# Optimization experiments

Hardware: AMD Instinct MI355X
Metric: run time of the kernel (lower is better)

Reference implementation:

```python
import math
import jax, jax.numpy as jnp
from jax import lax
import numpy as np

D_MODEL = 1024
BATCH = 4
SEQ = 4096
DEPTH = 2
DEC_BATCH = 8
DEC_SEQ = 64
PAST_LEN = 1024

CHUNK = 64
DA_HEADS = 4
DA_HEAD_DIM = 64
DA_VDIM = 2 * DA_HEAD_DIM
DA_WIDTH = DA_HEADS * DA_VDIM
ML_HEADS = 4
ML_HEAD_DIM = 64
ML_WIDTH = ML_HEADS * ML_HEAD_DIM
ML_CONV = 4
CM_GROUPS = 4
CM_WIDTH = 256
CM_GROUP_DIM = CM_WIDTH // CM_GROUPS
CM_CHUNK = 128
MIX_WIDTH = DA_WIDTH + ML_WIDTH + CM_WIDTH
SPLIT_SIZES = (DA_WIDTH, DA_WIDTH, DA_WIDTH, ML_WIDTH, ML_WIDTH, ML_WIDTH, ML_HEADS, ML_HEADS, CM_WIDTH, CM_WIDTH)
IN_WIDTH = sum(SPLIT_SIZES)
PEER_HEADS = 8
PEER_KEYS = 128
PEER_EXPERTS = PEER_KEYS * PEER_KEYS
PEER_QDIM = 256
PEER_HALF = PEER_QDIM // 2
PEER_TOPK = 16
PEER_BLOCK = 128
REL_BUCKETS = 32
REL_MAX_DIST = 128
QBLOCK = 128
EPS = 1e-6
NEG_INF = -1e30


def rmsnorm(x, g):
    xf = x.astype(jnp.float32)
    y = xf * lax.rsqrt(jnp.mean(xf * xf, axis=-1, keepdims=True) + EPS)
    return (y * g.astype(jnp.float32)).astype(x.dtype)


def split_proj(p):
    offs = [int(o) for o in np.cumsum(SPLIT_SIZES)[:-1]]
    return jnp.split(p, offs, axis=-1)


def rel_bucket(rel):
    half = REL_BUCKETS // 2
    max_exact = half // 2
    ret = jnp.where(rel > 0, half, 0)
    n = jnp.abs(rel)
    nf = jnp.maximum(n, 1).astype(jnp.float32)
    large = max_exact + (jnp.log(nf / max_exact) / math.log(REL_MAX_DIST / max_exact)
                         * (half - max_exact)).astype(jnp.int32)
    large = jnp.minimum(large, half - 1)
    return ret + jnp.where(n < max_exact, n, large)


def rel_bias(q_pos, k_pos, table):
    b = rel_bucket(k_pos[None, :] - q_pos[:, None])
    return jnp.transpose(table[b], (2, 0, 1)).astype(jnp.float32)


def diff_weights(q, k, bias, mask, lam):
    s = jnp.einsum('bqhcd,bkhcd->bhcqk', q, k).astype(jnp.float32) * (DA_HEAD_DIM ** -0.5)
    s = s + bias[None, :, None]
    if mask is not None:
        s = jnp.where(mask, s, NEG_INF)
    p = jax.nn.softmax(s, axis=-1)
    return p[:, :, 0] - lam * p[:, :, 1]


def diff_attention_prompt(q, k, v, rel_table, lam):
    B, S = q.shape[0], q.shape[1]
    nb = S // QBLOCK
    kk = k.reshape(B, S, DA_HEADS, 2, DA_HEAD_DIM)
    k_pos = jnp.arange(S)
    qb = jnp.moveaxis(q.reshape(B, nb, QBLOCK, DA_HEADS, 2, DA_HEAD_DIM), 1, 0)

    def block(args):
        qi, bi = args
        q_pos = bi * QBLOCK + jnp.arange(QBLOCK)
        mask = (k_pos[None, :] // CHUNK) <= (q_pos[:, None] // CHUNK)
        a = diff_weights(qi, kk, rel_bias(q_pos, k_pos, rel_table), mask, lam)
        return jnp.einsum('bhqk,bkhv->bqhv', a.astype(v.dtype), v)

    o = lax.map(block, (qb, jnp.arange(nb)))
    return jnp.moveaxis(o, 0, 1).reshape(B, S, DA_HEADS, DA_VDIM)


def diff_attention_step(q, k_all, v_all, rel_table, lam, past_len):
    B, L = q.shape[0], q.shape[1]
    K = k_all.shape[1]
    kk = k_all.reshape(B, K, DA_HEADS, 2, DA_HEAD_DIM)
    q_pos = past_len + jnp.arange(L)
    k_pos = jnp.arange(K)
    a = diff_weights(q, kk, rel_bias(q_pos, k_pos, rel_table), None, lam)
    return jnp.einsum('bhqk,bkhv->bqhv', a.astype(v_all.dtype), v_all)


def causal_conv(x, prev, w, b):
    L = x.shape[1]
    xp = jnp.concatenate([prev, x], axis=1)
    y = b
    for i in range(ML_CONV):
        y = y + xp[:, i:i + L] * w[i]
    return y, xp[:, xp.shape[1] - (ML_CONV - 1):]


def mlstm_chunk(state, inp):
    C, n, m = state
    q, k, v, ig, lf = inp
    L = q.shape[2]
    F = jnp.cumsum(lf, axis=-1)
    causal = jnp.tril(jnp.ones((L, L), dtype=bool))
    D = jnp.where(causal, F[..., :, None] - F[..., None, :] + ig[..., None, :], NEG_INF)
    inter = F + m[..., None]
    m_t = jnp.maximum(inter, jnp.max(D, axis=-1))
    Sw = jnp.einsum('bhtd,bhsd->bhts', q, k) * jnp.exp(D - m_t[..., None])
    iw = jnp.exp(inter - m_t)
    num = jnp.einsum('bhts,bhsv->bhtv', Sw, v) + iw[..., None] * jnp.einsum('bhtd,bhdv->bhtv', q, C)
    den = jnp.sum(Sw, axis=-1) + iw * jnp.einsum('bhtd,bhd->bht', q, n)
    h = num / jnp.maximum(jnp.abs(den), jnp.exp(-m_t))[..., None]
    FL = F[..., -1]
    tail = FL[..., None] - F + ig
    m_new = jnp.maximum(FL + m, jnp.max(tail, axis=-1))
    wc = jnp.exp(FL + m - m_new)
    ws = jnp.exp(tail - m_new[..., None])
    C_new = wc[..., None, None] * C + jnp.einsum('bhs,bhsd,bhsv->bhdv', ws, k, v)
    n_new = wc[..., None] * n + jnp.einsum('bhs,bhsd->bhd', ws, k)
    return (C_new, n_new, m_new), h


def peer(x2d, w_q, sub_keys, u_tab, v_tab):
    T = x2d.shape[0]
    Tp = ((T + PEER_BLOCK - 1) // PEER_BLOCK) * PEER_BLOCK
    xb = jnp.pad(x2d, ((0, Tp - T), (0, 0))).reshape(Tp // PEER_BLOCK, PEER_BLOCK, D_MODEL)
    keys = sub_keys.astype(jnp.float32)

    def block(xi):
        q = (xi @ w_q).astype(jnp.float32).reshape(PEER_BLOCK, PEER_HEADS, PEER_QDIM)
        q = q * lax.rsqrt(jnp.mean(q * q, axis=-1, keepdims=True) + EPS)
        q = q.reshape(PEER_BLOCK, PEER_HEADS, 2, PEER_HALF)
        s = jnp.einsum('thcd,hckd->thck', q, keys)
        v1, i1 = lax.top_k(s[:, :, 0], PEER_TOPK)
        v2, i2 = lax.top_k(s[:, :, 1], PEER_TOPK)
        cand = (v1[..., :, None] + v2[..., None, :]).reshape(PEER_BLOCK, PEER_HEADS, PEER_TOPK * PEER_TOPK)
        vs, ci = lax.top_k(cand, PEER_TOPK)
        e = (jnp.take_along_axis(i1, ci // PEER_TOPK, axis=-1) * PEER_KEYS
             + jnp.take_along_axis(i2, ci % PEER_TOPK, axis=-1))
        g = jax.nn.softmax(vs, axis=-1)
        act = jax.nn.gelu(jnp.einsum('thkd,td->thk', u_tab[e], xi).astype(jnp.float32), approximate=False)
        return jnp.einsum('thk,thkd->td', (g * act).astype(v_tab.dtype), v_tab[e])

    y = lax.map(block, xb).reshape(Tp, D_MODEL)
    return y[:T]


def layer(x, past, l, rel_table, norm1_g, w_in, da_lambda, da_subln_g, ml_conv_w, ml_conv_b,
          ml_wq, ml_wk, ml_gate_b, ml_norm_g, ml_skip, cm_norm_g, cm_ws, cm_b, w_out,
          norm2_g, peer_wq, peer_keys, peer_u, peer_v):
    B, L = x.shape[0], x.shape[1]
    f32 = jnp.float32
    lam_init = 0.8 - 0.6 * math.exp(-0.3 * l)
    xn = rmsnorm(x, norm1_g)
    qa, ka, va, mc, mv, mo, mi, mf, cu, cv = split_proj(xn @ w_in)

    q = qa.reshape(B, L, DA_HEADS, 2, DA_HEAD_DIM)
    k_rows = ka.reshape(B, L, DA_HEADS, 2 * DA_HEAD_DIM)
    v_rows = va.reshape(B, L, DA_HEADS, DA_VDIM)
    lp = da_lambda.astype(f32)
    lam = jnp.exp(jnp.sum(lp[0] * lp[1])) - jnp.exp(jnp.sum(lp[2] * lp[3])) + lam_init
    if past is None:
        o_da = diff_attention_prompt(q, k_rows, v_rows, rel_table, lam)
    else:
        past_k, past_v = past[0], past[1]
        k_all = jnp.concatenate([past_k, k_rows], axis=1)
        v_all = jnp.concatenate([past_v, v_rows], axis=1)
        o_da = diff_attention_step(q, k_all, v_all, rel_table, lam, past_k.shape[1])
    o_da = (rmsnorm(o_da, da_subln_g) * (1.0 - lam_init)).reshape(B, L, DA_WIDTH)

    prev = jnp.zeros((B, ML_CONV - 1, ML_WIDTH), x.dtype) if past is None else past[5]
    cc, conv_new = causal_conv(mc, prev, ml_conv_w, ml_conv_b)
    cc = jax.nn.silu(cc)
    cch = cc.reshape(B, L, ML_HEADS, ML_HEAD_DIM)
    qm = jnp.einsum('blhd,hde->bhle', cch, ml_wq).astype(f32)
    km = jnp.einsum('blhd,hde->bhle', cch, ml_wk).astype(f32) * (ML_HEAD_DIM ** -0.5)
    vm = jnp.transpose(mv.reshape(B, L, ML_HEADS, ML_HEAD_DIM), (0, 2, 1, 3)).astype(f32)
    ig = jnp.transpose((mi + ml_gate_b[0]).astype(f32), (0, 2, 1))
    lf = jax.nn.log_sigmoid(jnp.transpose((mf + ml_gate_b[1]).astype(f32), (0, 2, 1)))
    if past is None:
        nc = L // CHUNK
        state0 = (jnp.zeros((B, ML_HEADS, ML_HEAD_DIM, ML_HEAD_DIM), f32),
                  jnp.zeros((B, ML_HEADS, ML_HEAD_DIM), f32),
                  jnp.zeros((B, ML_HEADS), f32))

        def to_chunks(t):
            return jnp.moveaxis(t.reshape(t.shape[:2] + (nc, CHUNK) + t.shape[3:]), 2, 0)

        (C_new, n_new, m_new), hs = lax.scan(
            mlstm_chunk, state0,
            (to_chunks(qm), to_chunks(km), to_chunks(vm), to_chunks(ig), to_chunks(lf)))
        h = jnp.moveaxis(hs, 0, 2).reshape(B, ML_HEADS, L, ML_HEAD_DIM)
    else:
        (C_new, n_new, m_new), h = mlstm_chunk(
            (past[2].astype(f32), past[3].astype(f32), past[4].astype(f32)), (qm, km, vm, ig, lf))
    h = jnp.transpose(h, (0, 2, 1, 3))
    hn = rmsnorm(h, ml_norm_g.reshape(ML_HEADS, ML_HEAD_DIM)).reshape(B, L, ML_WIDTH).astype(x.dtype)
    o_ml = (hn + ml_skip * cc) * jax.nn.sigmoid(mo)

    u = jax.nn.gelu(cu, approximate=False)
    vcm = rmsnorm(jax.nn.gelu(cv, approximate=False), cm_norm_g)
    ws = cm_ws * jnp.tril(jnp.ones((CM_CHUNK, CM_CHUNK), cm_ws.dtype))
    vg = vcm.reshape(B, L, CM_GROUPS, CM_GROUP_DIM)
    if past is None:
        nchunk = L // CM_CHUNK
        vgc = vg.reshape(B, nchunk, CM_CHUNK, CM_GROUPS, CM_GROUP_DIM)
        mixed = jnp.einsum('gts,bnsgd->bntgd', ws, vgc) + cm_b.T[None, None, :, :, None]
        mixed = mixed.reshape(B, L, CM_WIDTH)
    else:
        mixed = jnp.einsum('gts,bsgd->btgd', ws[:, :L, :L], vg) + cm_b[:, :L].T[None, :, :, None]
        mixed = mixed.reshape(B, L, CM_WIDTH)
    o_cm = u * mixed

    x = x + jnp.concatenate([o_da, o_ml, o_cm], axis=-1) @ w_out
# ... rest of the reference not shown
```

## Files before the change

### kernel.hip

```cpp
#include <hip/hip_runtime.h>
#include <hip/hip_cooperative_groups.h>
#include <cstdio>
#include <cstdint>

namespace cg = cooperative_groups;

typedef unsigned short bf16_t;
typedef __attribute__((ext_vector_type(8))) __bf16 bf16x8;
typedef __attribute__((ext_vector_type(2))) __bf16 bf16x2;
typedef __attribute__((ext_vector_type(16))) float f32x16;
typedef __attribute__((ext_vector_type(2))) float f32x2;

#define D_MODEL 1024
#define NTOK 16896
#define NPROMPT 16384
#define SEQ 4096
#define NIN 2816
#define EPS 1e-6f
#define LOG2E 1.4426950408889634f
#define SKEYS 1088
#define NCU_UNITS 1056

constexpr size_t O_Y_P = 0;
constexpr size_t O_Y_S = O_Y_P + 16777216;
// ... 550 lines not shown
              int t = mt * 128 + wm * 64 + i * 32 + (r & 3) + 8 * (r >> 2) + 4 * lh;
              float v = acc[i][j][r];
              if (t < NPROMPT) {
                p.out[O_K_P + (size_t)l * (4 * 4096 * 512) + (size_t)t * 512 + n2] = v;
                p.Kb()[(size_t)t * 512 + n2] = f2bf(v);
              } else {
                int ts = t - NPROMPT, b = ts >> 6, ii = ts & 63;
                p.out[O_K_S + (size_t)l * (8 * 64 * 512) + (size_t)ts * 512 + n2] = v;
                p.Kbs()[((size_t)(l * 8 + b) * SKEYS + 1024 + ii) * 512 + n2] = f2bf(v);
              }
            }
          } else if (nt < 12) {
            const int n2 = n - 1024, h = n2 >> 7, dv = n2 & 127;
#pragma unroll
            for (int rg = 0; rg < 4; ++rg) {
              int tb = mt * 128 + wm * 64 + i * 32 + 8 * rg + 4 * lh;
              float v0 = acc[i][j][rg * 4 + 0], v1 = acc[i][j][rg * 4 + 1], v2 = acc[i][j][rg * 4 + 2], v3 = acc[i][j][rg * 4 + 3];
              uint2 pk = make_uint2(pack2(v0, v1), pack2(v2, v3));
              int posblk = 2 * lh + (rg & 1);
              if (tb < NPROMPT) {
                float* o = p.out + O_V_P + (size_t)l * (4 * 4096 * 512) + (size_t)tb * 512 + n2;
                o[0] = v0; o[512] = v1; o[1024] = v2; o[1536] = v3;
                int b = tb >> 12, s = tb & 4095;
                int pos = (s & ~15) + posblk * 4;
                *reinterpret_cast<uint2*>(p.Vt() + ((size_t)(b * 4 + h) * 128 + dv) * SEQ + pos) = pk;
              } else {
                int ts = tb - NPROMPT, b = ts >> 6, ii = ts & 63;
                float* o = p.out + O_V_S + (size_t)l * (8 * 64 * 512) + (size_t)ts * 512 + n2;
                o[0] = v0; o[512] = v1; o[1024] = v2; o[1536] = v3;
                int pos = 1024 + (ii & ~15) + posblk * 4;
                *reinterpret_cast<uint2*>(p.Vts() + ((size_t)((l * 8 + b) * 4 + h) * 128 + dv) * SKEYS + pos) = pk;
              }
            }
          } else {
            const int n2 = n - 1536;
            const bool act = (n >= 2304);
#pragma unroll
            for (int r = 0; r < 16; ++r) {
              int t = mt * 128 + wm * 64 + i * 32 + (r & 3) + 8 * (r >> 2) + 4 * lh;
              float v = acc[i][j][r];
              if (act) v = gelu_exact(v);
              p.P5()[(size_t)t * 1280 + n2] = v;
            }
          }
        }
      (void)seg;
    }
  }
}

__device__ __forceinline__ void ph_attn(const Params& p, int l, char* smem, int bid, int nblk) {
  const int tid = tid_opaque(), lane = tid & 63, w = tid >> 6;
  const int c = w >> 1, qhalf = w & 1, lr = lane & 31, lh = lane >> 5;
  char* sK = smem;
  char* sV = smem + 16384;
  float* sLut = reinterpret_cast<float*>(smem + 32768);
  char* sQ = smem + 33792 + w * 4096;
  float* sO2 = reinterpret_cast<float*>(smem);
  const float lam = p.lam()[l];
  const float lam_init = 0.8f - 0.6f * expf(-0.3f * (float)l);

  for (int uu = bid; uu < 1056; uu += nblk) {
    int b, h, qc, S, qrow0; const bf16_t *Kbase, *Vbase;
    bool samp = false; int u2 = uu;
    if (uu >= 752 && uu < 784) samp = true; else if (uu >= 784) u2 = uu - 32;
    if (!samp) {
      qc = 63 - (u2 >> 4); int bh = u2 & 15; b = bh >> 2; h = bh & 3; S = SEQ;
      Kbase = p.Kb() + (size_t)b * SEQ * 512 + h * 128;
      Vbase = p.Vt() + (size_t)(b * 4 + h) * 128 * SEQ;
      qrow0 = b * SEQ + qc * 64;
    } else {
      int us = uu - 752; b = us >> 2; h = us & 3; qc = 16; S = SKEYS;
      Kbase = p.Kbs() + (size_t)(l * 8 + b) * SKEYS * 512 + h * 128;
      Vbase = p.Vts() + (size_t)((l * 8 + b) * 4 + h) * 128 * SKEYS;
      qrow0 = NPROMPT + b * 64;
    }
    const int ntiles = qc + 1;
    __syncthreads();
    sLut[tid] = p.lut()[h * 256 + tid];
    {
      const int qc8 = lane & 7, qr = lane >> 3;
#pragma unroll
      for (int j = 0; j < 4; ++j) {
        int row = qr + 8 * j;
        uint4 v = *reinterpret_cast<const uint4*>(p.Qb() + (size_t)(qrow0 + qhalf * 32 + row) * 512 + h * 128 + c * 64 + qc8 * 8);
        *reinterpret_cast<uint4*>(sQ + row * 128 + ((qc8 ^ ((row >> 1) & 7)) * 16)) = v;
      }
    }
    f32x16 o[4];
#pragma unroll
    for (int d = 0; d < 4; ++d)
#pragma unroll
      for (int r = 0; r < 16; ++r) o[d][r] = 0.f;
    float m_run = -1e30f, l_run = 0.f;
    const float c15 = p.lut()[h * 256];

    uint4 rk0, rk1, rk2, rk3, rv0, rv1, rv2, rv3;
    const int kc = tid & 15, kr = tid >> 4;
    const int vc = tid & 7, vr = tid >> 3;
    const char* Kt = reinterpret_cast<const char*>(Kbase);
    const char* Vb = reinterpret_cast<const char*>(Vbase);
    const unsigned koff = (unsigned)kr * 1024u + (unsigned)kc * 16u;
    const unsigned voff = (unsigned)vr * (unsigned)(S * 2) + (unsigned)vc * 16u;
    const size_t vjs = (size_t)S * 64;
#define ATTN_GL1(KT, J, RK, RV)                                                                              \
  RK = *reinterpret_cast<const uint4*>(Kt + ((size_t)((KT) * 64 + 16 * (J)) * 1024) + koff);                 \
  RV = *reinterpret_cast<const uint4*>(Vb + ((size_t)(J) * vjs + (size_t)(KT) * 128) + voff);
#define ATTN_GLOAD(KT) ATTN_GL1(KT, 0, rk0, rv0) ATTN_GL1(KT, 1, rk1, rv1) ATTN_GL1(KT, 2, rk2, rv2) ATTN_GL1(KT, 3, rk3, rv3)
#define ATTN_SW1(J, RK, RV)                                                                                  \
  {                                                                                                          \
    int row = kr + 16 * (J); int pc = (kc & 7) ^ ((row >> 1) & 7);                                           \
    *reinterpret_cast<uint4*>(sK + (kc >> 3) * 8192 + row * 128 + pc * 16) = RK;                             \
    int row2 = vr + 32 * (J); int pc2 = vc ^ ((row2 >> 1) & 7);                                              \
    *reinterpret_cast<uint4*>(sV + row2 * 128 + pc2 * 16) = RV;                                              \
  }
    ATTN_GLOAD(0)
    for (int kt = 0; kt < ntiles; ++kt) {
      __syncthreads();
      ATTN_SW1(0, rk0, rv0) ATTN_SW1(1, rk1, rv1) ATTN_SW1(2, rk2, rv2) ATTN_SW1(3, rk3, rv3)
      __syncthreads();
      if (kt + 1 < ntiles) { ATTN_GLOAD(kt + 1) }
      f32x16 s[2];
#pragma unroll
      for (int kb = 0; kb < 2; ++kb) {
#pragma unroll
        for (int r = 0; r < 16; ++r) s[kb][r] = 0.f;
#pragma unroll
        for (int ks = 0; ks < 4; ++ks) {
          int row = kb * 32 + lr; int pc = (ks * 2 + lh) ^ ((row >> 1) & 7);
          bf16x8 kf = as_bf16x8(*reinterpret_cast<const uint4*>(sK + c * 8192 + row * 128 + pc * 16));
          bf16x8 qf = as_bf16x8(*reinterpret_cast<const uint4*>(sQ + lr * 128 + (((ks * 2 + lh) ^ ((lr >> 1) & 7)) * 16)));
          s[kb] = __builtin_amdgcn_mfma_f32_32x32x16_bf16(kf, qf, s[kb], 0, 0, 0);
        }
      }
      if (kt >= qc - 2) {
        const int base = (kt - qc) * 64 - (qhalf * 32 + lr) + 191 + 4 * lh;
#pragma unroll
        for (int kb = 0; kb < 2; ++kb)
#pragma unroll
          for (int r = 0; r < 16; ++r) s[kb][r] += sLut[base + kb * 32 + (r & 3) + 8 * (r >> 2)];
      } else {
#pragma unroll
        for (int kb = 0; kb < 2; ++kb)
#pragma unroll
          for (int r = 0; r < 16; ++r) s[kb][r] += c15;
      }
      float mx = s[0][0];
#pragma unroll
      for (int kb = 0; kb < 2; ++kb)
#pragma unroll
        for (int r = 0; r < 16; ++r) mx = fmaxf(mx, s[kb][r]);
      mx = swap32_max(mx);
      const float m_new = fmaxf(m_run, mx);
      const float alpha = __builtin_amdgcn_exp2f(m_run - m_new);
      m_run = m_new;
      float ps = 0.f;
#pragma unroll
      for (int kb = 0; kb < 2; ++kb)
#pragma unroll
        for (int r = 0; r < 16; ++r) { float pv = __builtin_amdgcn_exp2f(s[kb][r] - m_new); s[kb][r] = pv; ps += pv; }
      l_run = l_run * alpha + ps;
#pragma unroll
      for (int d = 0; d < 4; ++d)
#pragma unroll
        for (int r = 0; r < 16; ++r) o[d][r] *= alpha;
#pragma unroll
      for (int ks2 = 0; ks2 < 4; ++ks2) {
        const int kb = ks2 >> 1, sh = (ks2 & 1) * 8;
        uint4 pw = make_uint4(pack2(s[kb][sh + 0], s[kb][sh + 1]), pack2(s[kb][sh + 2], s[kb][sh + 3]),
                              pack2(s[kb][sh + 4], s[kb][sh + 5]), pack2(s[kb][sh + 6], s[kb][sh + 7]));
        bf16x8 pf = as_bf16x8(pw);
#pragma unroll
        for (int d = 0; d < 4; ++d) {
          int row = d * 32 + lr; int pc = (ks2 * 2 + lh) ^ ((row >> 1) & 7);
          bf16x8 vf = as_bf16x8(*reinterpret_cast<const uint4*>(sV + row * 128 + pc * 16));
          o[d] = __builtin_amdgcn_mfma_f32_32x32x16_bf16(vf, pf, o[d], 0, 0, 0);
        }
        __builtin_amdgcn_sched_barrier(0);
      }
    }
    float lt = swap32_sum(l_run);
    float inv = 1.f / lt;
    __syncthreads();
    if (c == 1) {
#pragma unroll
      for (int d = 0; d < 4; ++d)
#pragma unroll
        for (int r = 0; r < 16; ++r) sO2[(qhalf * 64 + d * 16 + r) * 64 + lane] = o[d][r] * inv;
    }
    __syncthreads();
    if (c == 0) {
      float ss = 0.f;
#pragma unroll
      for (int d = 0; d < 4; ++d)
#pragma unroll
        for (int r = 0; r < 16; ++r) {
          float v = o[d][r] * inv - lam * sO2[(qhalf * 64 + d * 16 + r) * 64 + lane];
          o[d][r] = v; ss += v * v;
        }
      ss = swap32_sum(ss);
      const float rn = rsqrtf(ss * (1.f / 128.f) + EPS) * (1.f - lam_init);
      const float* gs = p.da_subln_g() + l * 128;
      bf16_t* orow = p.xn() + (size_t)(qrow0 + qhalf * 32 + lr) * 1024 + h * 128;
#pragma unroll
      for (int d = 0; d < 4; ++d)
#pragma unroll
        for (int rg = 0; rg < 4; ++rg) {
          int dv = d * 32 + 8 * rg + 4 * lh;
          float4 g4 = *reinterpret_cast<const float4*>(gs + dv);
          uint2 pk = make_uint2(pack2(o[d][rg * 4 + 0] * rn * g4.x, o[d][rg * 4 + 1] * rn * g4.y),
                                pack2(o[d][rg * 4 + 2] * rn * g4.z, o[d][rg * 4 + 3] * rn * g4.w));
          *reinterpret_cast<uint2*>(orow + dv) = pk;
        }
    }
  }
}


template <int K>
__device__ __forceinline__ void mfma32_f32(f32x16& acc, const float* a, int a_rs, int a_ks, const float* b, int b_ks, int b_js, int lane) {
  const float* ap = a + (lane & 31) * a_rs + (lane >> 5) * a_ks;
  const float* bp = b + (lane >> 5) * b_ks + (lane & 31) * b_js;
#pragma unroll 8
  for (int k = 0; k < K; k += 2) acc = __builtin_amdgcn_mfma_f32_32x32x2f32(ap[k * a_ks], bp[k * b_ks], acc, 0, 0, 0);
}
__device__ __forceinline__ void zero16(f32x16& a) {
#pragma unroll
  for (int r = 0; r < 16; ++r) a[r] = 0.f;
}

__device__ __forceinline__ void ph_mlconv(const Params& p, int l, char* smem, int bid, int nblk) {
  const int tid = tid_opaque();
  float* s_mc = reinterpret_cast<float*>(smem);
  float* s_cc = s_mc + 67 * 64;
  float* s_wq = s_cc + 64 * 65;
  float* s_wk = s_wq + 4096;
  for (int u = bid; u < 264 * 4; u += nblk) {
    const int ci = u >> 2, h = u & 3;
    int token0, bq; bool samp = ci >= 256;
    if (!samp) token0 = ci * 64; else token0 = NPROMPT + (ci - 256) * 64;
    bq = samp ? (ci - 256) : (ci >> 6);
    const int cidx = samp ? 0 : (ci & 63);
    __syncthreads();
    for (int i = tid; i < 67 * 64; i += 256) {
      int r = i >> 6, d = i & 63;
      float v;
      if (r >= 3) v = p.P5()[(size_t)(token0 + r - 3) * 1280 + h * 64 + d];
      else if (samp) v = p.st_conv()[((size_t)(l * 8 + bq) * 3 + r) * 256 + h * 64 + d];
      else if (cidx == 0) v = 0.f;
      else v = p.P5()[(size_t)(token0 + r - 3) * 1280 + h * 64 + d];
      s_mc[i] = v;
    }
    for (int i = tid; i < 4096; i += 256) {
      s_wq[i] = p.ml_wq()[(size_t)(l * 4 + h) * 4096 + i];
      s_wk[i] = p.ml_wk()[(size_t)(l * 4 + h) * 4096 + i];
    }
    __syncthreads();
    {
      const int d = tid & 63, t0 = tid >> 6;
      const int ch = h * 64 + d;
      const float w0 = p.ml_conv_w()[(l * 4 + 0) * 256 + ch], w1 = p.ml_conv_w()[(l * 4 + 1) * 256 + ch];
// ... 459 lines not shown
#pragma unroll 1
    for (int k0 = 0; k0 < 128; k0 += 8) {
      uint4 ur[8], vr[8];
#pragma unroll
      for (int q = 0; q < 8; ++q) {
        const int kk = (k0 & 63) + q;
        const int e = (k0 < 64) ? __builtin_amdgcn_readlane(e_lo, kk) : __builtin_amdgcn_readlane(e_hi, kk);
        ur[q] = *reinterpret_cast<const uint4*>(u8 + (size_t)e * 1024 + loff);
        vr[q] = *reinterpret_cast<const uint4*>(v8 + (size_t)e * 1024 + loff);
      }
#pragma unroll
      for (int q = 0; q < 8; ++q) {
        const int kk = (k0 & 63) + q;
        const float gt = __int_as_float((k0 < 64) ? __builtin_amdgcn_readlane(__float_as_int(g_lo), kk) : __builtin_amdgcn_readlane(__float_as_int(g_hi), kk));
        const float su = __int_as_float((k0 < 64) ? __builtin_amdgcn_readlane(__float_as_int(s_lo), kk) : __builtin_amdgcn_readlane(__float_as_int(s_hi), kk));
        float d = wave_sum(dot16_fp8(xf, ur[q])) * su;
        const float wgt = gt * gelu_exact(d);
        axpy16_fp8(y, wgt, vr[q]);
      }
    }
    if (DRY) {
#pragma unroll
      for (int i = 0; i < 16; ++i) asm volatile("" ::"v"(y[i]));
      continue;
    }
    float* xr = p.x() + (size_t)t * 1024 + lane * 16;
#pragma unroll
    for (int j = 0; j < 4; ++j) {
      float4 a = reinterpret_cast<float4*>(xr)[j];
      a.x += y[4 * j]; a.y += y[4 * j + 1]; a.z += y[4 * j + 2]; a.w += y[4 * j + 3];
      reinterpret_cast<float4*>(xr)[j] = a;
    }
  }
}

enum { PH_PREP = 0, PH_NORM1, PH_GEMM_IN, PH_ATTN, PH_MLCONV, PH_MCHAIN, PH_MLU, PH_MLSCAN, PH_MLOUT, PH_CMLP,
       PH_GEMM_OUT, PH_NORM2, PH_GEMM_PQ, PH_GEMM_SC, PH_TOPK, PH_GATHER, PH_FINAL };

__device__ __forceinline__ Params phase_params(const Params& kp, bool with_inputs) {
  Params q;
  size_t z = 0;
  asm volatile("" : "+s"(z));
  q.out = kp.out + z;
  q.ws = kp.ws + z;
  q.in[0] = kp.in[0] + z;
  q.in[1] = kp.in[1] + z;
  if (with_inputs) {
#pragma unroll
    for (int i = 2; i < 30; ++i) q.in[i] = kp.in[i] + z;
  }
  return q;
}


#define XB_TMO      128
#define XB_XCNT(j)  (256  + 64 * (j))
#define XB_XSUB(j)  (1280 + 64 * (j))
#define XB_XGEN(j)  (2304 + 64 * (j))
#define XB_TOP      3328
#define XB_TOPGEN   3392
#define XCD_BAR_WORDS 3456
#define XB_SPIN_CAP (1u << 22)
__device__ __forceinline__ unsigned xb_ld(unsigned* p)              { return __hip_atomic_load(p, __ATOMIC_RELAXED, __HIP_MEMORY_SCOPE_AGENT); }
__device__ __forceinline__ unsigned xb_add(unsigned* p, unsigned v) { return __hip_atomic_fetch_add(p, v, __ATOMIC_RELAXED, __HIP_MEMORY_SCOPE_AGENT); }
__device__ __forceinline__ unsigned xb_xcc_id() { return (unsigned)__builtin_amdgcn_s_getreg((3 << 11) | 20) & 0xFu; }
#define XB_SPIN(cond, bar) do { unsigned _sp = 0; while (cond) { __builtin_amdgcn_s_sleep(1); \
    if ((++_sp & 255u) == 0u) { if (xb_ld(&(bar)[XB_TMO])) break; if (_sp > XB_SPIN_CAP) { atomicAdd(&(bar)[XB_TMO], 1u); break; } } } } while (0)

struct XcdBarrier { unsigned* bar; unsigned x; volatile LAS unsigned* st; };

__device__ __forceinline__ XcdBarrier xcd_barrier_post(unsigned* bar, volatile LAS unsigned* st) {
  XcdBarrier b; b.bar = bar; b.x = xb_xcc_id(); b.st = st;
  if (threadIdx.x == 0) (void)xb_add(&bar[XB_XCNT(b.x)], 1u);
  return b;
}
__device__ __forceinline__ void xcd_barrier_complete(unsigned* bar, unsigned x, unsigned& nloc, unsigned& nx) {
  const unsigned G = gridDim.x * gridDim.y * gridDim.z;
  unsigned sum, cnt, mine, sp = 0u;
  for (;;) {
    sum = 0u; cnt = 0u; mine = 0u;
#pragma unroll
    for (unsigned j = 0; j < 16; ++j) { const unsigned c = xb_ld(&bar[XB_XCNT(j)]); sum += c; cnt += (c > 0u) ? 1u : 0u; mine = (j == x) ? c : mine; }
    if (sum == G) break;
    __builtin_amdgcn_s_sleep(1);
    if ((++sp & 255u) == 0u) { if (xb_ld(&bar[XB_TMO])) break; if (sp > XB_SPIN_CAP) { atomicAdd(&bar[XB_TMO], 1u); break; } }
  }
  nloc = mine > 0u ? mine : 1u; nx = cnt > 0u ? cnt : 1u;
}
__device__ __forceinline__ void xcd_barrier(const XcdBarrier& b) {
  asm volatile("s_waitcnt vmcnt(0)" ::: "memory");
  __syncthreads();
  if (threadIdx.x == 0) {
    unsigned* bar = b.bar;
    __builtin_amdgcn_s_waitcnt(0);
    unsigned nloc = b.st[0], nx = b.st[1];
    if (nloc == 0u) { xcd_barrier_complete(bar, b.x, nloc, nx); b.st[0] = nloc; b.st[1] = nx; }
    const unsigned old = xb_add(&bar[XB_XSUB(b.x)], 1u);
    const unsigned gen = old / nloc;
    if (old + 1u == (gen + 1u) * nloc) {
      __builtin_amdgcn_fence(__ATOMIC_RELEASE, "agent");
      asm volatile("s_waitcnt vmcnt(0)" ::: "memory");
      const unsigned og = xb_add(&bar[XB_TOP], 1u);
      const unsigned tg = og / nx;
      if (og + 1u == (tg + 1u) * nx) xb_add(&bar[XB_TOPGEN], 1u);
      else XB_SPIN(xb_ld(&bar[XB_TOPGEN]) == tg, bar);
      __builtin_amdgcn_fence(__ATOMIC_ACQUIRE, "agent");
      xb_add(&bar[XB_XGEN(b.x)], 1u);
      asm volatile("s_waitcnt vmcnt(0)" ::: "memory");
    } else {
      XB_SPIN(xb_ld(&bar[XB_XGEN(b.x)]) == gen, bar);
      __builtin_amdgcn_fence(__ATOMIC_ACQUIRE, "agent");
      asm volatile("s_waitcnt vmcnt(0)" ::: "memory");
    }
  }
  __syncthreads();
}

#define GSYNC() xcd_barrier(xb)
#define PP(wi) phase_params(p, wi)
#define BN bid_opaque(bid), nblk_opaque(nblk)

template <int L>
__device__ __forceinline__ void layer_phases(const Params& p, char* smem, const XcdBarrier& xb, int bid, int nblk) {
  ph_rmsnorm<0>(PP(false), L, BN);
#if PROBE == 11
  GSYNC();
  ph_rmsnorm<0>(PP(false), L, BN);
#endif
  GSYNC();
  ph_gemm<EPI_WIN>(PP(false), L, smem, BN);
#if PROBE == 1
  GSYNC();
  ph_gemm<EPI_WIN>(PP(false), L, smem, BN);
#endif
  GSYNC();
  ph_attn(PP(false), L, smem, BN);
#if PROBE == 4
  GSYNC();
  ph_attn(PP(false), L, smem, BN);
#endif
  ph_mlconv(PP(false), L, smem, BN);
#if PROBE == 8 || PROBE == 20
  GSYNC();
  ph_mlconv(PP(false), L, smem, BN);
#endif
  ph_cmlp(PP(false), L, smem, BN);
#if PROBE == 7 || PROBE == 20
  GSYNC();
  ph_cmlp(PP(false), L, smem, BN);
#endif
  GSYNC();
  ph_mlU(PP(false), L, smem, BN);
#if PROBE == 9 || PROBE == 20
  GSYNC();
  ph_mlU(PP(false), L, smem, BN);
#endif
  GSYNC();
  ph_mlscan(PP(false), L, BN);
#if PROBE == 10 || PROBE == 20
  GSYNC();
  ph_mlscan(PP(false), L, BN);
#endif
  GSYNC();
  ph_mlout(PP(false), L, smem, BN);
#if PROBE == 6 || PROBE == 20
  GSYNC();
  ph_mlout(PP(false), L, smem, BN);
#endif
  GSYNC();
  ph_gemm<EPI_WOUT>(PP(false), L, smem, BN);
  GSYNC();
  ph_rmsnorm<1>(PP(false), L, BN);
  GSYNC();
  ph_gemm<EPI_PQ>(PP(false), L, smem, BN);
#if PROBE == 2
  GSYNC();
  ph_gemm<EPI_PQ>(PP(false), L, smem, BN);
#endif
  GSYNC();
  ph_gemm<EPI_SC>(PP(false), L, smem, BN);
#if PROBE == 3
  GSYNC();
  ph_gemm<EPI_SC>(PP(false), L, smem, BN);
#endif
  GSYNC();
  ph_topk(PP(false), L, smem, BN);
#if PROBE == 5
  GSYNC();
  ph_topk(PP(false), L, smem, BN);
#endif
  GSYNC();
  ph_gather<false>(PP(false), L, BN);
  GSYNC();
}

__global__ void __launch_bounds__(256, 2) mega_kernel(Params p) {
  __shared__ __attribute__((aligned(16))) char smem[SMEM_BYTES];
  __shared__ uint4 xb_words;
  cg::grid_group grid = cg::this_grid();
  const int bid = blockIdx.x, nblk = gridDim.x;
  if (threadIdx.x == 0) xb_words = make_uint4(0u, 0u, 0u, 0u);
  __syncthreads();
  XcdBarrier xb = xcd_barrier_post(reinterpret_cast<unsigned*>(p.ws), (volatile LAS unsigned*)&xb_words);
  grid.sync();
  ph_prep(PP(true), smem, BN);
#if PROBE == 12
  GSYNC();
  ph_prep(PP(true), smem, BN);
#endif
  GSYNC();
  layer_phases<0>(p, smem, xb, bid, nblk);
  layer_phases<1>(p, smem, xb, bid, nblk);
  ph_rmsnorm<2>(PP(false), 0, BN);
}

static inline size_t align_up(size_t v, size_t a) { return (v + a - 1) / a * a; }

extern "C" void kernel_launch(void* const* d_in, const int* in_sizes, int n_in, void* d_out, int out_size, void* d_ws,
                              size_t ws_size, hipStream_t stream) {
  Params p{};
  for (int i = 0; i < 30; ++i) p.in[i] = reinterpret_cast<const float*>(d_in[i]);
  p.out = reinterpret_cast<float*>(d_out);
  p.ws = reinterpret_cast<char*>(d_ws);
  if (WS_NEED > ws_size) { fprintf(stderr, "workspace too small: need %zu have %zu\n", (size_t)WS_NEED, ws_size); return; }
  static int grid_blocks = 0;
  if (!grid_blocks) {
    int dev = 0, cus = 0, per_cu = 0;
    hipGetDevice(&dev);
    hipDeviceGetAttribute(&cus, hipDeviceAttributeMultiprocessorCount, dev);
    hipOccupancyMaxActiveBlocksPerMultiprocessor(&per_cu, mega_kernel, 256, 0);
    if (per_cu > 2) per_cu = 2;
    if (per_cu < 1) per_cu = 1;
    grid_blocks = cus * per_cu;
  }
  hipMemsetAsync(d_ws, 0, 16384, stream);
  void* args[] = {&p};
  hipError_t e = hipLaunchCooperativeKernel((void*)mega_kernel, dim3(grid_blocks), dim3(256), args, 0, stream);
  if (e != hipSuccess) fprintf(stderr, "cooperative launch failed: %s (grid %d)\n", hipGetErrorString(e), grid_blocks);
}
```

Baseline: 3.359 ms.

## Pipeline attention via LDS async loads and fuse PEER gather with next RMSNorm

The attention phase now double-buffers K/V tiles with global_load_lds, keeps Q fragments in registers, prefetches fragments ahead of the MFMAs and skips the output rescale when no lane's running max grows. The PEER gather is rewritten to handle groups of tokens per wave, sorting experts by bucket and software-pipelining the fp8 expert loads. Its epilogue also does the residual add, the next layer's RMSNorm, and the mLSTM gate projection or final norm, which removes the separate rmsnorm phases and their grid barriers. The cost is higher register and LDS pressure and a more complex scheduling path.

Result: faster. 3.149 ms (-6.2%).

```diff
diff --git a/kernel.hip b/kernel.hip
--- a/kernel.hip
+++ b/kernel.hip
@@ -626,10 +626,7 @@
 __device__ __forceinline__ void ph_attn(const Params& p, int l, char* smem, int bid, int nblk) {
   const int tid = tid_opaque(), lane = tid & 63, w = tid >> 6;
   const int c = w >> 1, qhalf = w & 1, lr = lane & 31, lh = lane >> 5;
-  char* sK = smem;
-  char* sV = smem + 16384;
-  float* sLut = reinterpret_cast<float*>(smem + 32768);
-  char* sQ = smem + 33792 + w * 4096;
+  float* sLut = reinterpret_cast<float*>(smem + 65536);
   float* sO2 = reinterpret_cast<float*>(smem);
   const float lam = p.lam()[l];
   const float lam_init = 0.8f - 0.6f * expf(-0.3f * (float)l);
@@ -652,14 +649,12 @@
     const int ntiles = qc + 1;
     __syncthreads();
     sLut[tid] = p.lut()[h * 256 + tid];
+    if (tid < 128) sLut[256 + tid] = p.da_subln_g()[l * 128 + tid];
+    bf16x8 qf[4];
     {
-      const int qc8 = lane & 7, qr = lane >> 3;
-#pragma unroll
-      for (int j = 0; j < 4; ++j) {
-        int row = qr + 8 * j;
-        uint4 v = *reinterpret_cast<const uint4*>(p.Qb() + (size_t)(qrow0 + qhalf * 32 + row) * 512 + h * 128 + c * 64 + qc8 * 8);
-        *reinterpret_cast<uint4*>(sQ + row * 128 + ((qc8 ^ ((row >> 1) & 7)) * 16)) = v;
-      }
+      const bf16_t* qrow = p.Qb() + (size_t)(qrow0 + qhalf * 32 + lr) * 512 + h * 128 + c * 64 + lh * 8;
+#pragma unroll
+      for (int ks = 0; ks < 4; ++ks) qf[ks] = as_bf16x8(*reinterpret_cast<const uint4*>(qrow + ks * 16));
     }
     f32x16 o[4];
 #pragma unroll
@@ -669,90 +664,117 @@
     float m_run = -1e30f, l_run = 0.f;
     const float c15 = p.lut()[h * 256];
 
-    uint4 rk0, rk1, rk2, rk3, rv0, rv1, rv2, rv3;
-    const int kc = tid & 15, kr = tid >> 4;
-    const int vc = tid & 7, vr = tid >> 3;
     const char* Kt = reinterpret_cast<const char*>(Kbase);
     const char* Vb = reinterpret_cast<const char*>(Vbase);
-    const unsigned koff = (unsigned)kr * 1024u + (unsigned)kc * 16u;
-    const unsigned voff = (unsigned)vr * (unsigned)(S * 2) + (unsigned)vc * 16u;
-    const size_t vjs = (size_t)S * 64;
-#define ATTN_GL1(KT, J, RK, RV)                                                                              \
-  RK = *reinterpret_cast<const uint4*>(Kt + ((size_t)((KT) * 64 + 16 * (J)) * 1024) + koff);                 \
-  RV = *reinterpret_cast<const uint4*>(Vb + ((size_t)(J) * vjs + (size_t)(KT) * 128) + voff);
-#define ATTN_GLOAD(KT) ATTN_GL1(KT, 0, rk0, rv0) ATTN_GL1(KT, 1, rk1, rv1) ATTN_GL1(KT, 2, rk2, rv2) ATTN_GL1(KT, 3, rk3, rv3)
-#define ATTN_SW1(J, RK, RV)                                                                                  \
-  {                                                                                                          \
-    int row = kr + 16 * (J); int pc = (kc & 7) ^ ((row >> 1) & 7);                                           \
-    *reinterpret_cast<uint4*>(sK + (kc >> 3) * 8192 + row * 128 + pc * 16) = RK;                             \
-    int row2 = vr + 32 * (J); int pc2 = vc ^ ((row2 >> 1) & 7);                                              \
-    *reinterpret_cast<uint4*>(sV + row2 * 128 + pc2 * 16) = RV;                                              \
-  }
-    ATTN_GLOAD(0)
+    const int g_r8 = lane >> 3, g_pc = lane & 7;
+#define ATTN_STAGE(KT, BUF)                                                                                         \
+  _Pragma("unroll") for (int j = 0; j < 4; ++j) {                                                                   \
+    const int I = w * 4 + j;                                                                                        \
+    const int rk = (I & 7) * 8 + g_r8;                                                                              \
+    const unsigned kof = (unsigned)rk * 1024u + (unsigned)(I >> 3) * 128u + (unsigned)((g_pc ^ ((rk >> 1) & 7)) * 16); \
+    __builtin_amdgcn_global_load_lds((const unsigned*)(Kt + (size_t)(KT) * 65536 + kof),                            \
+                                     (LAS unsigned*)(smem + (BUF) * 32768 + I * 1024 + lane * 16), 16, 0, 0);       \
+    const int rv = I * 8 + g_r8;                                                                                    \
+    const unsigned vof = (unsigned)rv * (unsigned)(S * 2) + (unsigned)((g_pc ^ ((rv >> 1) & 7)) * 16);              \
+    __builtin_amdgcn_global_load_lds((const unsigned*)(Vb + (size_t)(KT) * 128 + vof),                              \
+                                     (LAS unsigned*)(smem + (BUF) * 32768 + 16384 + I * 1024 + lane * 16), 16, 0, 0); \
+  }
+    ATTN_STAGE(0, 0)
+    __syncthreads();
     for (int kt = 0; kt < ntiles; ++kt) {
-      __syncthreads();
-      ATTN_SW1(0, rk0, rv0) ATTN_SW1(1, rk1, rv1) ATTN_SW1(2, rk2, rv2) ATTN_SW1(3, rk3, rv3)
-      __syncthreads();
-      if (kt + 1 < ntiles) { ATTN_GLOAD(kt + 1) }
+      const int buf = kt & 1;
+      if (kt + 1 < ntiles) { ATTN_STAGE(kt + 1, buf ^ 1) }
+      const char* sK = smem + buf * 32768;
+      const char* sV = sK + 16384;
       f32x16 s[2];
-#pragma unroll
-      for (int kb = 0; kb < 2; ++kb) {
-#pragma unroll
-        for (int r = 0; r < 16; ++r) s[kb][r] = 0.f;
-#pragma unroll
-        for (int ks = 0; ks < 4; ++ks) {
-          int row = kb * 32 + lr; int pc = (ks * 2 + lh) ^ ((row >> 1) & 7);
-          bf16x8 kf = as_bf16x8(*reinterpret_cast<const uint4*>(sK + c * 8192 + row * 128 + pc * 16));
-          bf16x8 qf = as_bf16x8(*reinterpret_cast<const uint4*>(sQ + lr * 128 + (((ks * 2 + lh) ^ ((lr >> 1) & 7)) * 16)));
-          s[kb] = __builtin_amdgcn_mfma_f32_32x32x16_bf16(kf, qf, s[kb], 0, 0, 0);
+      {
+        bf16x8 kf[2][4];
+#pragma unroll
+        for (int kb = 0; kb < 2; ++kb)
+#pragma unroll
+          for (int ks = 0; ks < 4; ++ks) {
+            int row = kb * 32 + lr; int pc = (ks * 2 + lh) ^ ((row >> 1) & 7);
+            kf[kb][ks] = as_bf16x8(*reinterpret_cast<const uint4*>(sK + c * 8192 + row * 128 + pc * 16));
+          }
+        __builtin_amdgcn_sched_barrier(0);
+#pragma unroll
+        for (int kb = 0; kb < 2; ++kb) {
+#pragma unroll
+          for (int r = 0; r < 16; ++r) s[kb][r] = 0.f;
+#pragma unroll
+          for (int ks = 0; ks < 4; ++ks) s[kb] = __builtin_amdgcn_mfma_f32_32x32x16_bf16(kf[kb][ks], qf[ks], s[kb], 0, 0, 0);
         }
       }
+      bf16x8 vfa[2][4];
+#pragma unroll
+      for (int k2 = 0; k2 < 2; ++k2)
+#pragma unroll
+        for (int d = 0; d < 4; ++d) {
+          int row = d * 32 + lr; int pc = (k2 * 2 + lh) ^ ((row >> 1) & 7);
+          vfa[k2][d] = as_bf16x8(*reinterpret_cast<const uint4*>(sV + row * 128 + pc * 16));
+        }
+      __builtin_amdgcn_sched_barrier(0);
+      float boff = c15;
       if (kt >= qc - 2) {
         const int base = (kt - qc) * 64 - (qhalf * 32 + lr) + 191 + 4 * lh;
 #pragma unroll
         for (int kb = 0; kb < 2; ++kb)
 #pragma unroll
           for (int r = 0; r < 16; ++r) s[kb][r] += sLut[base + kb * 32 + (r & 3) + 8 * (r >> 2)];
-      } else {
-#pragma unroll
-        for (int kb = 0; kb < 2; ++kb)
-#pragma unroll
-          for (int r = 0; r < 16; ++r) s[kb][r] += c15;
+        boff = 0.f;
       }
       float mx = s[0][0];
 #pragma unroll
       for (int kb = 0; kb < 2; ++kb)
 #pragma unroll
         for (int r = 0; r < 16; ++r) mx = fmaxf(mx, s[kb][r]);
-      mx = swap32_max(mx);
-      const float m_new = fmaxf(m_run, mx);
-      const float alpha = __builtin_amdgcn_exp2f(m_run - m_new);
-      m_run = m_new;
+      mx = swap32_max(mx) + boff;
+      if (__any(mx > m_run)) {
+        const float m_new = fmaxf(m_run, mx);
+        const float alpha = __builtin_amdgcn_exp2f(m_run - m_new);
+        m_run = m_new;
+        l_run *= alpha;
+#pragma unroll
+        for (int d = 0; d < 4; ++d)
+#pragma unroll
+          for (int r = 0; r < 16; ++r) o[d][r] *= alpha;
+      }
+      const float eoff = boff - m_run;
       float ps = 0.f;
 #pragma unroll
       for (int kb = 0; kb < 2; ++kb)
 #pragma unroll
-        for (int r = 0; r < 16; ++r) { float pv = __builtin_amdgcn_exp2f(s[kb][r] - m_new); s[kb][r] = pv; ps += pv; }
-      l_run = l_run * alpha + ps;
-#pragma unroll
-      for (int d = 0; d < 4; ++d)
-#pragma unroll
-        for (int r = 0; r < 16; ++r) o[d][r] *= alpha;
+        for (int r = 0; r < 16; ++r) { float pv = __builtin_amdgcn_exp2f(s[kb][r] + eoff); s[kb][r] = pv; ps += pv; }
+      l_run += ps;
+      bf16x8 pf[4];
 #pragma unroll
       for (int ks2 = 0; ks2 < 4; ++ks2) {
         const int kb = ks2 >> 1, sh = (ks2 & 1) * 8;
         uint4 pw = make_uint4(pack2(s[kb][sh + 0], s[kb][sh + 1]), pack2(s[kb][sh + 2], s[kb][sh + 3]),
                               pack2(s[kb][sh + 4], s[kb][sh + 5]), pack2(s[kb][sh + 6], s[kb][sh + 7]));
-        bf16x8 pf = as_bf16x8(pw);
-#pragma unroll
-        for (int d = 0; d < 4; ++d) {
-          int row = d * 32 + lr; int pc = (ks2 * 2 + lh) ^ ((row >> 1) & 7);
-          bf16x8 vf = as_bf16x8(*reinterpret_cast<const uint4*>(sV + row * 128 + pc * 16));
-          o[d] = __builtin_amdgcn_mfma_f32_32x32x16_bf16(vf, pf, o[d], 0, 0, 0);
-        }
-        __builtin_amdgcn_sched_barrier(0);
-      }
-    }
+        pf[ks2] = as_bf16x8(pw);
+      }
+      __builtin_amdgcn_sched_barrier(0);
+#define ATTN_VREAD(DST, K2)                                                                        \
+  _Pragma("unroll") for (int d = 0; d < 4; ++d) {                                                  \
+    int row = d * 32 + lr; int pc = ((K2) * 2 + lh) ^ ((row >> 1) & 7);                            \
+    DST[d] = as_bf16x8(*reinterpret_cast<const uint4*>(sV + row * 128 + pc * 16));                 \
+  }
+#define ATTN_PV(SRC, K2) \
+  _Pragma("unroll") for (int d = 0; d < 4; ++d) o[d] = __builtin_amdgcn_mfma_f32_32x32x16_bf16(SRC[d], pf[K2], o[d], 0, 0, 0);
+      bf16x8 vfc[4];
+      ATTN_VREAD(vfc, 2)
+      ATTN_PV(vfa[0], 0)
+      __builtin_amdgcn_sched_barrier(0);
+      ATTN_VREAD(vfa[0], 3)
+      ATTN_PV(vfa[1], 1)
+      __builtin_amdgcn_sched_barrier(0);
+      ATTN_PV(vfc, 2)
+      ATTN_PV(vfa[0], 3)
+      __syncthreads();
+    }
+    int lane_e = lane; asm volatile("" : "+v"(lane_e));
+    const int lr_e = lane_e & 31, lh_e = lane_e >> 5;
     float lt = swap32_sum(l_run);
     float inv = 1.f / lt;
     __syncthreads();
@@ -760,7 +782,7 @@
 #pragma unroll
       for (int d = 0; d < 4; ++d)
 #pragma unroll
-        for (int r = 0; r < 16; ++r) sO2[(qhalf * 64 + d * 16 + r) * 64 + lane] = o[d][r] * inv;
+        for (int r = 0; r < 16; ++r) sO2[(qhalf * 64 + d * 16 + r) * 64 + lane_e] = o[d][r] * inv;
     }
     __syncthreads();
     if (c == 0) {
@@ -769,18 +791,18 @@
       for (int d = 0; d < 4; ++d)
 #pragma unroll
         for (int r = 0; r < 16; ++r) {
-          float v = o[d][r] * inv - lam * sO2[(qhalf * 64 + d * 16 + r) * 64 + lane];
+          float v = o[d][r] * inv - lam * sO2[(qhalf * 64 + d * 16 + r) * 64 + lane_e];
           o[d][r] = v; ss += v * v;
         }
       ss = swap32_sum(ss);
       const float rn = rsqrtf(ss * (1.f / 128.f) + EPS) * (1.f - lam_init);
-      const float* gs = p.da_subln_g() + l * 128;
-      bf16_t* orow = p.xn() + (size_t)(qrow0 + qhalf * 32 + lr) * 1024 + h * 128;
+      const float* gs = sLut + 256;
+      bf16_t* orow = p.xn() + (size_t)(qrow0 + qhalf * 32 + lr_e) * 1024 + h * 128;
 #pragma unroll
       for (int d = 0; d < 4; ++d)
 #pragma unroll
         for (int rg = 0; rg < 4; ++rg) {
-          int dv = d * 32 + 8 * rg + 4 * lh;
+          int dv = d * 32 + 8 * rg + 4 * lh_e;
           float4 g4 = *reinterpret_cast<const float4*>(gs + dv);
           uint2 pk = make_uint2(pack2(o[d][rg * 4 + 0] * rn * g4.x, o[d][rg * 4 + 1] * rn * g4.y),
                                 pack2(o[d][rg * 4 + 2] * rn * g4.z, o[d][rg * 4 + 3] * rn * g4.w));
@@ -1346,6 +1368,223 @@
   return q;
 }
 
+
+#define GT 4
+typedef __attribute__((ext_vector_type(4))) float f32x4;
+
+__device__ __forceinline__ float dot16_fp8v(const f32x2* x2, uint4 u) {
+  f32x2 acc = x2[0] * __builtin_amdgcn_cvt_pk_f32_fp8(u.x, false);
+  acc += x2[1] * __builtin_amdgcn_cvt_pk_f32_fp8(u.x, true);
+  acc += x2[2] * __builtin_amdgcn_cvt_pk_f32_fp8(u.y, false);
+  acc += x2[3] * __builtin_amdgcn_cvt_pk_f32_fp8(u.y, true);
+  acc += x2[4] * __builtin_amdgcn_cvt_pk_f32_fp8(u.z, false);
+  acc += x2[5] * __builtin_amdgcn_cvt_pk_f32_fp8(u.z, true);
+  acc += x2[6] * __builtin_amdgcn_cvt_pk_f32_fp8(u.w, false);
+  acc += x2[7] * __builtin_amdgcn_cvt_pk_f32_fp8(u.w, true);
+  return acc.x + acc.y;
+}
+__device__ __forceinline__ void axpy16_fp8v(f32x2* y2, float wgt, uint4 v) {
+  const f32x2 w2 = {wgt, wgt};
+  y2[0] += w2 * __builtin_amdgcn_cvt_pk_f32_fp8(v.x, false);
+  y2[1] += w2 * __builtin_amdgcn_cvt_pk_f32_fp8(v.x, true);
+  y2[2] += w2 * __builtin_amdgcn_cvt_pk_f32_fp8(v.y, false);
+  y2[3] += w2 * __builtin_amdgcn_cvt_pk_f32_fp8(v.y, true);
+  y2[4] += w2 * __builtin_amdgcn_cvt_pk_f32_fp8(v.z, false);
+  y2[5] += w2 * __builtin_amdgcn_cvt_pk_f32_fp8(v.z, true);
+  y2[6] += w2 * __builtin_amdgcn_cvt_pk_f32_fp8(v.w, false);
+  y2[7] += w2 * __builtin_amdgcn_cvt_pk_f32_fp8(v.w, true);
+}
+
+struct GU { uint4 ur[4]; f32x4 su; };
+struct GV { uint4 vr[4]; f32x4 gt; };
+#define GREC 384
+__device__ __forceinline__ void gload_u(GU& U, const float* rec, int i4, const unsigned char* u8, unsigned loff) {
+  const f32x4 ev = *reinterpret_cast<const f32x4*>(rec + i4);
+  U.su = *reinterpret_cast<const f32x4*>(rec + 256 + i4);
+  const int e0 = __builtin_amdgcn_readfirstlane(__float_as_int(ev.x)), e1 = __builtin_amdgcn_readfirstlane(__float_as_int(ev.y));
+  const int e2 = __builtin_amdgcn_readfirstlane(__float_as_int(ev.z)), e3 = __builtin_amdgcn_readfirstlane(__float_as_int(ev.w));
+  U.ur[0] = *reinterpret_cast<const uint4*>(u8 + (size_t)e0 * 1024 + loff);
+  U.ur[1] = *reinterpret_cast<const uint4*>(u8 + (size_t)e1 * 1024 + loff);
+  U.ur[2] = *reinterpret_cast<const uint4*>(u8 + (size_t)e2 * 1024 + loff);
+  U.ur[3] = *reinterpret_cast<const uint4*>(u8 + (size_t)e3 * 1024 + loff);
+}
+__device__ __forceinline__ void gload_v(GV& V, const float* rec, int i4, const unsigned char* v8, unsigned loff) {
+  const f32x4 ev = *reinterpret_cast<const f32x4*>(rec + i4);
+  V.gt = *reinterpret_cast<const f32x4*>(rec + 128 + i4);
+  const int e0 = __builtin_amdgcn_readfirstlane(__float_as_int(ev.x)), e1 = __builtin_amdgcn_readfirstlane(__float_as_int(ev.y));
+  const int e2 = __builtin_amdgcn_readfirstlane(__float_as_int(ev.z)), e3 = __builtin_amdgcn_readfirstlane(__float_as_int(ev.w));
+  V.vr[0] = *reinterpret_cast<const uint4*>(v8 + (size_t)e0 * 1024 + loff);
+  V.vr[1] = *reinterpret_cast<const uint4*>(v8 + (size_t)e1 * 1024 + loff);
+  V.vr[2] = *reinterpret_cast<const uint4*>(v8 + (size_t)e2 * 1024 + loff);
+  V.vr[3] = *reinterpret_cast<const uint4*>(v8 + (size_t)e3 * 1024 + loff);
+}
+__device__ __forceinline__ void gstep(GU& U, GV& V, const uint4* xl, f32x2* y2, const float* nrec, int ni4,
+                                      const unsigned char* u8, const unsigned char* v8, unsigned loff, int lane) {
+  f32x2 x2[8];
+  {
+    const uint4 xa = xl[0], xb = xl[1];
+    x2[0] = f32x2{bf_lo(xa.x), bf_hi(xa.x)}; x2[1] = f32x2{bf_lo(xa.y), bf_hi(xa.y)};
+    x2[2] = f32x2{bf_lo(xa.z), bf_hi(xa.z)}; x2[3] = f32x2{bf_lo(xa.w), bf_hi(xa.w)};
+    x2[4] = f32x2{bf_lo(xb.x), bf_hi(xb.x)}; x2[5] = f32x2{bf_lo(xb.y), bf_hi(xb.y)};
+    x2[6] = f32x2{bf_lo(xb.z), bf_hi(xb.z)}; x2[7] = f32x2{bf_lo(xb.w), bf_hi(xb.w)};
+  }
+  float d[4], su[4];
+#pragma unroll
+  for (int q = 0; q < 4; ++q) { d[q] = dot16_fp8v(x2, U.ur[q]); su[q] = U.su[q]; }
+  gload_u(U, nrec, ni4, u8, loff);
+#pragma unroll
+  for (int q = 0; q < 4; ++q) d[q] = wave_sum(d[q]) * su[q];
+  float dv = d[0]; dv = (lane == 1) ? d[1] : dv; dv = (lane == 2) ? d[2] : dv; dv = (lane == 3) ? d[3] : dv;
+  const float av = gelu_exact(dv);
+#pragma unroll
+  for (int q = 0; q < 4; ++q) {
+    const float act = __int_as_float(__builtin_amdgcn_readlane(__float_as_int(av), q));
+    axpy16_fp8v(y2, V.gt[q] * act, V.vr[q]);
+  }
+  gload_v(V, nrec, ni4, v8, loff);
+}
+__device__ __forceinline__ void gsort_token(const Params& p, int t, float* rec, int lane) {
+  const int e0 = p.eidx()[(size_t)t * 128 + lane], e1 = p.eidx()[(size_t)t * 128 + 64 + lane];
+  const float g0 = p.egate()[(size_t)t * 128 + lane], g1 = p.egate()[(size_t)t * 128 + 64 + lane];
+  const float q0 = p.esu()[(size_t)t * 128 + lane], q1 = p.esu()[(size_t)t * 128 + 64 + lane];
+  int base = 0;
+#pragma unroll 4
+  for (int s = 0; s < 16; ++s) {
+    const unsigned long long m0 = __ballot((e0 >> 10) == s), m1 = __ballot((e1 >> 10) == s);
+    const int c0 = __popcll(m0), c1 = __popcll(m1);
+    const int p0 = base + (int)__builtin_amdgcn_mbcnt_hi((unsigned)(m0 >> 32), __builtin_amdgcn_mbcnt_lo((unsigned)m0, 0));
+    const int p1 = base + c0 + (int)__builtin_amdgcn_mbcnt_hi((unsigned)(m1 >> 32), __builtin_amdgcn_mbcnt_lo((unsigned)m1, 0));
+    if ((e0 >> 10) == s) { rec[p0] = __int_as_float(e0); rec[128 + p0] = g0; rec[256 + p0] = q0; }
+    if ((e1 >> 10) == s) { rec[p1] = __int_as_float(e1); rec[128 + p1] = g1; rec[256 + p1] = q1; }
+    base += c0 + c1;
+  }
+}
+__device__ __forceinline__ void gload_x(const Params& p, int t, uint4* xl, int lane) {
+  xl[0] = *reinterpret_cast<const uint4*>(p.xn() + (size_t)t * 1024 + lane * 16);
+  xl[1] = *reinterpret_cast<const uint4*>(p.xn() + (size_t)t * 1024 + lane * 16 + 8);
+}
+template <bool LAST>
+__device__ __forceinline__ void gstore_x(const Params& p, int l, int t, const f32x2* y2, int lane) {
+  float* xr = p.x() + (size_t)t * 1024 + lane * 16;
+  float4 a[4];
+  float ss = 0.f;
+#pragma unroll
+  for (int j = 0; j < 4; ++j) {
+    a[j] = reinterpret_cast<float4*>(xr)[j];
+    a[j].x += y2[2 * j].x; a[j].y += y2[2 * j].y; a[j].z += y2[2 * j + 1].x; a[j].w += y2[2 * j + 1].y;
+    ss += a[j].x * a[j].x + a[j].y * a[j].y + a[j].z * a[j].z + a[j].w * a[j].w;
+  }
+  ss = wave_sum(ss);
+  const float r = rsqrtf(ss * (1.f / 1024.f) + EPS);
+  if (LAST) {
+    const float* g = p.final_g() + lane * 16;
+    float* o = ((t < NPROMPT) ? p.out + O_Y_P + (size_t)t * 1024 : p.out + O_Y_S + (size_t)(t - NPROMPT) * 1024) + lane * 16;
+#pragma unroll
+    for (int j = 0; j < 4; ++j) {
+      const float4 gv = reinterpret_cast<const float4*>(g)[j];
+      reinterpret_cast<float4*>(o)[j] = make_float4(a[j].x * r * gv.x, a[j].y * r * gv.y, a[j].z * r * gv.z, a[j].w * r * gv.w);
+    }
+  } else {
+    const float* g = p.norm1_g() + (l + 1) * 1024 + lane * 16;
+#pragma unroll
+    for (int j = 0; j < 4; ++j) {
+      reinterpret_cast<float4*>(xr)[j] = a[j];
+      const float4 gv = reinterpret_cast<const float4*>(g)[j];
+      a[j].x *= r * gv.x; a[j].y *= r * gv.y; a[j].z *= r * gv.z; a[j].w *= r * gv.w;
+    }
+    uint4* o = reinterpret_cast<uint4*>(p.xn() + (size_t)t * 1024 + lane * 16);
+    o[0] = make_uint4(pack2(a[0].x, a[0].y), pack2(a[0].z, a[0].w), pack2(a[1].x, a[1].y), pack2(a[1].z, a[1].w));
+    o[1] = make_uint4(pack2(a[2].x, a[2].y), pack2(a[2].z, a[2].w), pack2(a[3].x, a[3].y), pack2(a[3].z, a[3].w));
+    float pre[8];
+#pragma unroll
+    for (int i = 0; i < 8; ++i) {
+      const float4* wr = reinterpret_cast<const float4*>(p.wg() + ((size_t)(l + 1) * 8 + i) * 1024 + lane * 16);
+      float s = 0.f;
+#pragma unroll
+      for (int j = 0; j < 4; ++j) {
+        const float4 wv = wr[j];
+        s += a[j].x * wv.x + a[j].y * wv.y + a[j].z * wv.z + a[j].w * wv.w;
+      }
+      pre[i] = wave_sum(s);
+    }
+    if (lane < 4) {
+      float ai = pre[0]; ai = lane == 1 ? pre[1] : ai; ai = lane == 2 ? pre[2] : ai; ai = lane == 3 ? pre[3] : ai;
+      float f = pre[4]; f = lane == 1 ? pre[5] : f; f = lane == 2 ? pre[6] : f; f = lane == 3 ? pre[7] : f;
+      p.ig()[(size_t)t * 4 + lane] = ai + p.ml_gate_b()[(l + 1) * 8 + lane];
+      const float z = f + p.ml_gate_b()[(l + 1) * 8 + 4 + lane];
+      p.lf()[(size_t)t * 4 + lane] = fminf(z, 0.f) - log1pf(expf(-fabsf(z)));
+    }
+  }
+}
+
+template <bool LAST>
+__device__ __forceinline__ void ph_gather2(const Params& p, int l, char* smem, int bid, int nblk) {
+  const int tid = tid_opaque(), lane = tid & 63, w = tid >> 6;
+  const unsigned char* u8 = p.ub8() + (size_t)l * 16384 * 1024;
+  const unsigned char* v8 = p.vb8() + (size_t)l * 16384 * 1024;
+  const unsigned loff = (unsigned)lane * 16u;
+  float* rec = reinterpret_cast<float*>(smem) + w * (GT * GREC);
+  uint4* xl = reinterpret_cast<uint4*>(smem + 4 * GT * GREC * 4) + (w * GT * 64 + lane) * 2;
+  const int rot = (bid & 7) * 4;
+  const int nwaves = nblk * 4, wg = bid * 4 + w;
+  const int nfull = (NTOK / (nwaves * GT)) * nwaves;
+  for (int grp = wg; grp < nfull; grp += nwaves) {
+    const int t0 = grp * GT;
+    int lane_s = lane; asm volatile("" : "+v"(lane_s));
+#pragma unroll 1
+    for (int ti = 0; ti < GT; ++ti) {
+      gload_x(p, t0 + ti, xl + ti * 128, lane_s);
+      gsort_token(p, t0 + ti, rec + ti * GREC, lane_s);
+    }
+    f32x2 y2[GT][8];
+#pragma unroll
+    for (int ti = 0; ti < GT; ++ti)
+#pragma unroll
+      for (int i = 0; i < 8; ++i) y2[ti][i] = f32x2{0.f, 0.f};
+    GU U; GV V;
+    gload_u(U, rec, (rot & 31) * 4, u8, loff);
+    gload_v(V, rec, (rot & 31) * 4, v8, loff);
+#pragma unroll 1
+    for (int b = 0; b < 32; ++b) {
+      const int bo = ((b + rot) & 31) * 4, bn = ((b + 1 + rot) & 31) * 4;
+      gstep(U, V, xl + 0 * 128, y2[0], rec + 1 * GREC, bo, u8, v8, loff, lane);
+      __builtin_amdgcn_sched_barrier(0);
+      gstep(U, V, xl + 1 * 128, y2[1], rec + 2 * GREC, bo, u8, v8, loff, lane);
+      __builtin_amdgcn_sched_barrier(0);
+      gstep(U, V, xl + 2 * 128, y2[2], rec + 3 * GREC, bo, u8, v8, loff, lane);
+      __builtin_amdgcn_sched_barrier(0);
+      gstep(U, V, xl + 3 * 128, y2[3], rec, bn, u8, v8, loff, lane);
+    }
+    int lane_e = lane; asm volatile("" : "+v"(lane_e));
+#pragma unroll
+    for (int ti = 0; ti < GT; ++ti) gstore_x<LAST>(p, l, t0 + ti, y2[ti], lane_e);
+  }
+  float* ysum = reinterpret_cast<float*>(smem + 4 * GT * GREC * 4 + 4 * GT * 2048);
+  for (int t = nfull * GT + bid; t < NTOK; t += nblk) {
+    f32x2 y2[8];
+    gload_x(p, t, xl, lane);
+#pragma unroll
+    for (int i = 0; i < 8; ++i) y2[i] = f32x2{0.f, 0.f};
+    gsort_token(p, t, rec, lane);
+    GU U; GV V;
+    gload_u(U, rec, (w * 8) * 4, u8, loff);
+    gload_v(V, rec, (w * 8) * 4, v8, loff);
+#pragma unroll 1
+    for (int b = 0; b < 8; ++b) gstep(U, V, xl, y2, rec, (w * 8 + ((b + 1) & 7)) * 4, u8, v8, loff, lane);
+    __syncthreads();
+#pragma unroll
+    for (int i = 0; i < 8; ++i) { ysum[w * 1024 + lane * 16 + 2 * i] = y2[i].x; ysum[w * 1024 + lane * 16 + 2 * i + 1] = y2[i].y; }
+    __syncthreads();
+    if (w == 0) {
+#pragma unroll
+      for (int i = 0; i < 8; ++i) {
+        y2[i].x += ysum[1024 + lane * 16 + 2 * i] + ysum[2048 + lane * 16 + 2 * i] + ysum[3072 + lane * 16 + 2 * i];
+        y2[i].y += ysum[1024 + lane * 16 + 2 * i + 1] + ysum[2048 + lane * 16 + 2 * i + 1] + ysum[3072 + lane * 16 + 2 * i + 1];
+      }
+      gstore_x<LAST>(p, l, t, y2, lane);
+    }
+  }
+}
 
 #define XB_TMO      128
 #define XB_XCNT(j)  (256  + 64 * (j))
@@ -1416,12 +1655,14 @@
 
 template <int L>
 __device__ __forceinline__ void layer_phases(const Params& p, char* smem, const XcdBarrier& xb, int bid, int nblk) {
+  if (L == 0) {
   ph_rmsnorm<0>(PP(false), L, BN);
 #if PROBE == 11
   GSYNC();
   ph_rmsnorm<0>(PP(false), L, BN);
 #endif
   GSYNC();
+  }
   ph_gemm<EPI_WIN>(PP(false), L, smem, BN);
 #if PROBE == 1
   GSYNC();
@@ -1484,7 +1725,7 @@
   ph_topk(PP(false), L, smem, BN);
 #endif
   GSYNC();
-  ph_gather<false>(PP(false), L, BN);
+  ph_gather2<(L == 1)>(PP(false), L, smem, BN);
   GSYNC();
 }
 
@@ -1505,7 +1746,6 @@
   GSYNC();
   layer_phases<0>(p, smem, xb, bid, nblk);
   layer_phases<1>(p, smem, xb, bid, nblk);
-  ph_rmsnorm<2>(PP(false), 0, BN);
 }
 
 static inline size_t align_up(size_t v, size_t a) { return (v + a - 1) / a * a; }
```
